# Kernel tuning notes

Measured on AMD Instinct MI355X. Metric: run time of the kernel, lower is better.

Reference implementation:

```python
"""Hybrid decoder trunk: DEPTH pre-norm residual layers over x (BATCH, SEQ, D_MODEL) -> (BATCH, SEQ, D_MODEL).
Even layers: one combined input projection feeding two parallel head groups, (A) sliding-window GQA with
learned per-head attention sinks and (B) differential attention. Their head outputs are concatenated and
passed through one output projection. Odd layers: (C) stick-breaking attention over all heads.
Every layer is followed by a gated FFN with a causal depthwise conv (width 3). One T5 relative-position bias
table (32 buckets x softmax heads) is shared by all layers and added to every softmax logit (A and B);
stick-breaking uses no positional encoding. A final RMSNorm is applied at the end.
"""
import math
import jax, jax.numpy as jnp
from jax import lax

D_MODEL = 1024
BATCH = 16
SEQ = 4096
DEPTH = 4

HEAD_DIM = 64
BLOCK = 128
A_HEADS = D_MODEL // (2 * HEAD_DIM)
A_KV_HEADS = 2
A_GROUP = A_HEADS // A_KV_HEADS
WINDOW = 128
B_HEADS = D_MODEL // (4 * HEAD_DIM)
B_VDIM = 2 * HEAD_DIM
C_HEADS = D_MODEL // HEAD_DIM
N_BUCKETS = 32
MAX_EXACT = N_BUCKETS // 2
MAX_DISTANCE = 128
SOFT_HEADS = A_HEADS + B_HEADS
A_Q = A_HEADS * HEAD_DIM
A_KV = A_KV_HEADS * HEAD_DIM
B_QK = B_HEADS * 2 * HEAD_DIM
B_V = B_HEADS * B_VDIM
EVEN_IN = A_Q + 2 * A_KV + 2 * B_QK + B_V
EVEN_OUT = A_Q + B_V
EVEN_SPLITS = [A_Q, A_Q + A_KV, A_Q + 2 * A_KV, A_Q + 2 * A_KV + B_QK, A_Q + 2 * A_KV + 2 * B_QK]
C_WIDTH = C_HEADS * HEAD_DIM
ODD_IN = 3 * C_WIDTH
D_FF = 2816
CONV_W = 3
N_EVEN = (DEPTH + 1) // 2
N_ODD = DEPTH // 2
EPS = 1e-6
SCALE = HEAD_DIM ** -0.5


def rms_norm(x, g):
    x32 = x.astype(jnp.float32)
    y = x32 * lax.rsqrt(jnp.mean(x32 * x32, axis=-1, keepdims=True) + EPS)
    return (y * g.astype(jnp.float32)).astype(x.dtype)


def t5_bucket(dist):
    """Causal T5 bucket of distance t - s (int32 >= 0 where used)."""
    n = jnp.maximum(dist, 0)
    nf = jnp.maximum(n, 1).astype(jnp.float32)
    large = MAX_EXACT + (jnp.log(nf / MAX_EXACT) / math.log(MAX_DISTANCE / MAX_EXACT)
                         * (N_BUCKETS - MAX_EXACT)).astype(jnp.int32)
    large = jnp.minimum(large, N_BUCKETS - 1)
    return jnp.where(n < MAX_EXACT, n, large)


def sliding_window_sink_attention(q, k, v, sinks, bias_table):
    """q: (B,S,A_HEADS,d); k,v: (B,S,A_KV_HEADS,d); sinks: (A_HEADS,). Returns (B,S,A_Q)."""
    bsz, seq = q.shape[:2]
    nb = seq // BLOCK
    qb = q.reshape(bsz, nb, BLOCK, A_KV_HEADS, A_GROUP, HEAD_DIM)

    def band(t):
        tb = t.reshape(bsz, nb, BLOCK, A_KV_HEADS, HEAD_DIM)
        prev = jnp.concatenate([jnp.zeros_like(tb[:, :1]), tb[:, :-1]], axis=1)
        return jnp.concatenate([prev, tb], axis=2)

    kb, vb = band(k), band(v)
    qi = jnp.arange(BLOCK)[:, None]
    kj = jnp.arange(2 * BLOCK)[None, :]
    dist = qi + BLOCK - kj
    in_window = (dist >= 0) & (dist < WINDOW)
    blk = jnp.arange(nb)[:, None, None]
    valid = in_window[None] & (blk * BLOCK - BLOCK + kj[None] >= 0)
    bias = bias_table[t5_bucket(dist)]
    bias = bias.reshape(BLOCK, 2 * BLOCK, A_KV_HEADS, A_GROUP).transpose(2, 3, 0, 1)
    s = jnp.einsum('bnqhgd,bnkhd->bnhgqk', qb, kb).astype(jnp.float32) * SCALE + bias
    s = jnp.where(valid[None, :, None, None], s, -jnp.inf)
    sink = sinks.astype(jnp.float32).reshape(A_KV_HEADS, A_GROUP)[None, None, :, :, None, None]
    m = jnp.maximum(jnp.max(s, axis=-1, keepdims=True), sink)
    p = jnp.exp(s - m)
    w = p / (jnp.sum(p, axis=-1, keepdims=True) + jnp.exp(sink - m))
    o = jnp.einsum('bnhgqk,bnkhd->bnqhgd', w.astype(v.dtype), vb)
    return o.reshape(bsz, seq, A_Q)


def differential_attention(q1, q2, k1, k2, v, lam, lambda_init, bias_table, gain):
    """q*,k*: (B,S,B_HEADS,d); v: (B,S,B_HEADS,2d). Causal; swept in query blocks. Returns (B,S,B_V)."""
    bsz, seq = q1.shape[:2]
    nb = seq // BLOCK
    kpos = jnp.arange(seq)

    def block(i):
        start = i * BLOCK
        qpos = start + jnp.arange(BLOCK)
        dist = qpos[:, None] - kpos[None, :]
        causal = dist >= 0
        bias = bias_table[t5_bucket(dist)].transpose(2, 0, 1)

        def probs(q, k):
            qb = lax.dynamic_slice_in_dim(q, start, BLOCK, axis=1)
            s = jnp.einsum('bqhd,bkhd->bhqk', qb, k).astype(jnp.float32) * SCALE + bias
            return jax.nn.softmax(jnp.where(causal, s, -jnp.inf), axis=-1)

        w = probs(q1, k1) - lam * probs(q2, k2)
        return jnp.einsum('bhqk,bkhe->bqhe', w.astype(v.dtype), v)

    o = lax.map(block, jnp.arange(nb))
    o = o.transpose(1, 0, 2, 3, 4).reshape(bsz, seq, B_HEADS, B_VDIM)
    o = rms_norm(o, gain) * (1.0 - lambda_init)
    return o.reshape(bsz, seq, B_V)


def stick_breaking_attention(q, k, v):
    """q,k,v: (B,S,C_HEADS,d). A[t,s] = beta_ts * prod_{s<j<t}(1-beta_tj), s < t. Returns (B,S,C_WIDTH)."""
    bsz, seq = q.shape[:2]
    nb = seq // BLOCK
    kpos = jnp.arange(seq)

    def block(i):
        start = i * BLOCK
        qb = lax.dynamic_slice_in_dim(q, start, BLOCK, axis=1)
        qpos = start + jnp.arange(BLOCK)
        strict = (qpos[:, None] - kpos[None, :]) > 0
        z = jnp.einsum('bqhd,bkhd->bhqk', qb, k).astype(jnp.float32) * SCALE
        log_beta = jax.nn.log_sigmoid(z)
        log_1m_beta = jnp.where(strict, log_beta - z, 0.0)
        later = lax.cumsum(log_1m_beta, axis=3, reverse=True) - log_1m_beta
        a = jnp.where(strict, jnp.exp(log_beta + later), 0.0)
        return jnp.einsum('bhqk,bkhd->bqhd', a.astype(v.dtype), v)

    o = lax.map(block, jnp.arange(nb))
    return o.transpose(1, 0, 2, 3, 4).reshape(bsz, seq, C_WIDTH)


def conv_gated_ffn(h, w_up, w_conv, b_conv, w_down):
    """h: (B,S,D). Up-projection -> causal depthwise conv (width 3) -> SiLU gate -> down-projection."""
    seq = h.shape[1]
    u = h @ w_up
    up = jnp.pad(u, ((0, 0), (CONV_W - 1, 0), (0, 0)))
    u = sum(up[:, tap:tap + seq] * w_conv[tap] for tap in range(CONV_W)) + b_conv
    gate, val = jnp.split(u, 2, axis=-1)
    return (jax.nn.silu(gate) * val) @ w_down


def setup_inputs(seed: int = 0) -> dict:
    key = jax.random.key(seed)
    ks = jax.random.split(key, 22)

    def nrm(k, shape, scale):
        return jax.random.normal(k, shape, jnp.float32) * scale

    return {
        "x": nrm(ks[0], (BATCH, SEQ, D_MODEL), 1.0),
        "rel_bias": nrm(ks[1], (N_BUCKETS, SOFT_HEADS), 0.5),
        "norm_mix": 1.0 + nrm(ks[2], (DEPTH, D_MODEL), 0.02),
        "norm_ffn": 1.0 + nrm(ks[3], (DEPTH, D_MODEL), 0.02),
        "norm_final": 1.0 + nrm(ks[4], (D_MODEL,), 0.02),
        "w_in_even": nrm(ks[5], (N_EVEN, D_MODEL, EVEN_IN), D_MODEL ** -0.5),
        "w_out_even": nrm(ks[6], (N_EVEN, EVEN_OUT, D_MODEL), EVEN_OUT ** -0.5),
        "sinks": nrm(ks[7], (N_EVEN, A_HEADS), 0.5),
        "lam_q1": nrm(ks[8], (N_EVEN, HEAD_DIM), 0.1),
        "lam_k1": nrm(ks[9], (N_EVEN, HEAD_DIM), 0.1),
        "lam_q2": nrm(ks[10], (N_EVEN, HEAD_DIM), 0.1),
        "lam_k2": nrm(ks[11], (N_EVEN, HEAD_DIM), 0.1),
        "diff_norm": 1.0 + nrm(ks[12], (N_EVEN, B_VDIM), 0.02),
        "w_in_odd": nrm(ks[13], (N_ODD, D_MODEL, ODD_IN), D_MODEL ** -0.5),
        "w_out_odd": nrm(ks[14], (N_ODD, C_WIDTH, D_MODEL), C_WIDTH ** -0.5),
        "ffn_up": nrm(ks[15], (DEPTH, D_MODEL, 2 * D_FF), D_MODEL ** -0.5),
        "ffn_conv": nrm(ks[16], (DEPTH, CONV_W, 2 * D_FF), CONV_W ** -0.5),
        "ffn_conv_b": nrm(ks[17], (DEPTH, 2 * D_FF), 0.02),
        "ffn_down": nrm(ks[18], (DEPTH, D_FF, D_MODEL), D_FF ** -0.5),
    }


def reference(x, rel_bias, norm_mix, norm_ffn, norm_final, w_in_even, w_out_even, sinks,
              lam_q1, lam_k1, lam_q2, lam_k2, diff_norm, w_in_odd, w_out_odd,
              ffn_up, ffn_conv, ffn_conv_b, ffn_down):
    bsz, seq = x.shape[:2]
    for layer in range(DEPTH):
        h = rms_norm(x, norm_mix[layer])
        if layer % 2 == 0:
            e = layer // 2
            proj = h @ w_in_even[e]
            aq, ak, av, bq, bk, bv = jnp.split(proj, EVEN_SPLITS, axis=-1)
            aq = aq.reshape(bsz, seq, A_HEADS, HEAD_DIM)
            ak = ak.reshape(bsz, seq, A_KV_HEADS, HEAD_DIM)
            av = av.reshape(bsz, seq, A_KV_HEADS, HEAD_DIM)
            oa = sliding_window_sink_attention(aq, ak, av, sinks[e], rel_bias[:, :A_HEADS])
            bq = bq.reshape(bsz, seq, B_HEADS, 2, HEAD_DIM)
            bk = bk.reshape(bsz, seq, B_HEADS, 2, HEAD_DIM)
            bv = bv.reshape(bsz, seq, B_HEADS, B_VDIM)
            lambda_init = 0.8 - 0.6 * math.exp(-0.3 * layer)
            lam = (jnp.exp(jnp.sum(lam_q1[e].astype(jnp.float32) * lam_k1[e].astype(jnp.float32)))
                   - jnp.exp(jnp.sum(lam_q2[e].astype(jnp.float32) * lam_k2[e].astype(jnp.float32)))
                   + lambda_init)
            ob = differential_attention(bq[..., 0, :], bq[..., 1, :], bk[..., 0, :], bk[..., 1, :], bv,
                                        lam, lambda_init, rel_bias[:, A_HEADS:], diff_norm[e])
            x = x + jnp.concatenate([oa, ob], axis=-1) @ w_out_even[e]
        else:
            o = layer // 2
            cq, ck, cv = jnp.split(h @ w_in_odd[o], 3, axis=-1)
            shp = (bsz, seq, C_HEADS, HEAD_DIM)
            oc = stick_breaking_attention(cq.reshape(shp), ck.reshape(shp), cv.reshape(shp))
            x = x + oc @ w_out_odd[o]
        h = rms_norm(x, norm_ffn[layer])
        x = x + conv_gated_ffn(h, ffn_up[layer], ffn_conv[layer], ffn_conv_b[layer], ffn_down[layer])
    return rms_norm(x, norm_final)
```

## Files before the change

kernel.hip:

```cpp
#include <hip/hip_runtime.h>
#include <hip/hip_cooperative_groups.h>
#include <cstdio>
#include <cstdint>
namespace cg = cooperative_groups;
namespace pg8 {
#define PG8_LAS __attribute__((address_space(3)))
typedef unsigned short bf16_t;
typedef short bf16x8 __attribute__((ext_vector_type(8)));
typedef float f32x4 __attribute__((ext_vector_type(4)));
typedef unsigned u32x4 __attribute__((ext_vector_type(4)));
constexpr int BM = 256, BK = 64, HALF = 128, HTB = HALF * BK * 2  , STAGE_BYTES = 8 * HTB, NXCD = 8, WGM = 8;

__host__ __device__ __forceinline__ int lds_byte(int r, int c) { const int st = (r >> 4) * 2 + (c >> 5), rr = r & 15, cc = c & 31, ob = rr * 64 + cc * 2; return st * 1024 + (ob ^ (((ob >> 9) & 1) << 5)); }
__host__ __device__ __forceinline__ void stage_rc(int b, int& R, int& C) { const int st = b / 1024, sb = b % 1024, swz = sb ^ (((sb >> 9) & 1) << 5); R = (st >> 1) * 16 + swz / 64; C = (st & 1) * 32 + (swz % 64) / 2; }
__host__ __device__ __forceinline__ int perm32(int rho) { const int n = rho >> 4, i = rho & 15; return 8 * (i >> 2) + 4 * n + (i & 3); }

struct Unit { int pm, pn; };
struct Gemm { const bf16_t* A; const bf16_t* Bt; int M, N, K; };

struct StaticOrder {
    int nM, nN, nwg, G, c;
    __host__ __device__ void init(int M, int N, int G_, int c_) { nM = M / BM; nN = N / BM; nwg = nM * nN; G = G_; c = c_; }
    __host__ __device__ bool next(int i, Unit& u) const {
        const long L = (long)i * G + c; if (L >= nwg) return false;
// ... 117 lines not shown
        if (wr == 1) PG8_BAR;
        PG8_WAIT_V(4); PG8_BAR;
        PG8_STAGE(PG8_SB(1, 0), cB + kstep, voffB); PG8_STAGE(PG8_SA(1, 0), cA + kstep, voffA); PG8_STAGE(PG8_SB(1, 1), cB + hstep + kstep, voffB);
        PG8_WAIT_V(6); PG8_BAR;
    }
    for (;;) {
        const bool has_next = S.next(ui + 1, nxt);
        const char* nA = has_next ? (const char*)g.A + (size_t)nxt.pm * tstep : cA; const char* nB = has_next ? (const char*)g.Bt + (size_t)nxt.pn * tstep : cB;
        for (int t = 0; t < nt; t += 2) {
            const bool last = (t == nt - 2);
            const char* a1 = cA + (size_t)(t + 1) * kstep;
            const char* a2 = last ? nA : cA + (size_t)(t + 2) * kstep; const char* b2 = last ? nB : cB + (size_t)(t + 2) * kstep;
            const char* a3 = a2 + kstep; const char* b3 = b2 + kstep;
            if (last && has_next) S.a_ready(nxt);
            if constexpr (SP2) {
            PG8_LDB(B0, 0, 0); PG8_LDB(B1, 0, 1); PG8_SCHED; PG8_LDA(At, 0, 0); PG8_STAGE(PG8_SA(1, 1), a1 + hstep, voffA);
            PG8_WAIT_V(8); PG8_WAIT_L(0); PG8_BAR; PG8_MMA(0, 0, At, B0); PG8_MMA(0, 1, At, B1); PG8_BAR; PG8_SCHED;
            PG8_LDA(At, 0, 1); PG8_STAGE(PG8_SB(0, 0), b2, voffB); PG8_STAGE(PG8_SB(0, 1), b2 + hstep, voffB); PG8_STAGE(PG8_SA(0, 0), a2, voffA);
            PG8_WAIT_V(8); PG8_WAIT_L(0); PG8_BAR; PG8_MMA(1, 0, At, B0); PG8_MMA(1, 1, At, B1); PG8_BAR; PG8_SCHED;
            PG8_LDB(B0, 1, 0); PG8_LDB(B1, 1, 1); PG8_SCHED; PG8_LDA(At, 1, 0); PG8_STAGE(PG8_SA(0, 1), a2 + hstep, voffA);
            PG8_WAIT_V(8); PG8_WAIT_L(0); PG8_BAR; PG8_MMA(0, 0, At, B0); PG8_MMA(0, 1, At, B1); PG8_BAR; PG8_SCHED;
            PG8_LDA(At, 1, 1); PG8_STAGE(PG8_SB(1, 0), b3, voffB); PG8_STAGE(PG8_SB(1, 1), b3 + hstep, voffB); PG8_STAGE(PG8_SA(1, 0), a3, voffA);
            PG8_WAIT_V(8); PG8_WAIT_L(0); PG8_BAR; PG8_MMA(1, 0, At, B0); PG8_MMA(1, 1, At, B1); PG8_BAR; PG8_SCHED;
            } else {
            PG8_LDB(B0, 0, 0); PG8_SCHED; PG8_LDA(At, 0, 0); PG8_STAGE(PG8_SA(1, 1), a1 + hstep, voffA);
            PG8_WAIT_L(8); PG8_BAR; PG8_WAIT_L(0); PG8_MMA(0, 0, At, B0); PG8_BAR; PG8_SCHED;
            PG8_LDB(B1, 0, 1); PG8_STAGE(PG8_SB(0, 0), b2, voffB);
            PG8_BAR; PG8_WAIT_L(0); PG8_MMA(0, 1, At, B1); PG8_BAR;
            PG8_LDA(At, 0, 1); PG8_STAGE(PG8_SA(0, 0), a2, voffA);
            PG8_BAR; PG8_WAIT_L(0); PG8_MMA(1, 0, At, B0); PG8_BAR; PG8_SCHED;
            PG8_STAGE(PG8_SB(0, 1), b2 + hstep, voffB);
            PG8_WAIT_V(6); PG8_BAR; PG8_MMA(1, 1, At, B1); PG8_BAR;
            PG8_LDB(B0, 1, 0); PG8_SCHED; PG8_LDA(At, 1, 0); PG8_STAGE(PG8_SA(0, 1), a2 + hstep, voffA);
            PG8_WAIT_L(8); PG8_BAR; PG8_WAIT_L(0); PG8_MMA(0, 0, At, B0); PG8_BAR; PG8_SCHED;
            PG8_LDB(B1, 1, 1); PG8_STAGE(PG8_SB(1, 0), b3, voffB);
            PG8_BAR; PG8_WAIT_L(0); PG8_MMA(0, 1, At, B1); PG8_BAR;
            PG8_LDA(At, 1, 1); PG8_STAGE(PG8_SA(1, 0), a3, voffA);
            PG8_BAR; PG8_WAIT_L(0); PG8_MMA(1, 0, At, B0); PG8_BAR; PG8_SCHED;
            PG8_STAGE(PG8_SB(1, 1), b3 + hstep, voffB);
            PG8_WAIT_V(6); PG8_BAR; PG8_MMA(1, 1, At, B1); PG8_BAR;
            }
        }
        if constexpr (ALIGN_EPI) { if (wr == 0) PG8_BAR; }
        if constexpr (!Epi::AFTER_DRAIN) { E(acc, cur, wr, wc, fr, fq); S.done(cur); }
        if (!has_next) break;
#pragma unroll
        for (int a = 0; a < 2; ++a)
#pragma unroll
            for (int b = 0; b < 2; ++b)
#pragma unroll
                for (int m = 0; m < 4; ++m)
#pragma unroll
                    for (int n = 0; n < 2; ++n) acc[a][b][m][n] = (f32x4){0.f, 0.f, 0.f, 0.f};
        cur = nxt; cA = nA; cB = nB; ++ui;
        if constexpr (ALIGN_EPI) { if (wr == 1) PG8_BAR; }
    }
    PG8_WAIT_V(0);
    if constexpr (!ALIGN_EPI) { if (wr == 0) PG8_BAR; }
    PG8_BAR;
    if constexpr (Epi::AFTER_DRAIN) { E.fused(acc, cur, wr, wc, fr, fq, lds, wid, lane); S.done(cur); }
#undef PG8_SA
#undef PG8_SB
#undef PG8_STAGE
#undef PG8_LDA
#undef PG8_LDB
#undef PG8_MMA
#undef PG8_WAIT_V
#undef PG8_WAIT_L
#undef PG8_BAR
#undef PG8_SCHED
}
}
namespace att {
#define ALAS __attribute__((address_space(3)))
typedef unsigned short bf16_t;
typedef short bf16x8 __attribute__((ext_vector_type(8)));
typedef float f32x16 __attribute__((ext_vector_type(16)));
typedef float f32x4 __attribute__((ext_vector_type(4)));
typedef unsigned u32x4 __attribute__((ext_vector_type(4)));
typedef unsigned u32x2 __attribute__((ext_vector_type(2)));
constexpr int KROW = 144;
constexpr int KBUF = 64 * KROW;
constexpr int VBUF = 128 * KROW;
constexpr int L_K = 0, L_V = 2 * KBUF, L_BT = L_V + 2 * VBUF, L_END = L_BT + 512;
constexpr float LOG2E = 1.4426950408889634f;
constexpr float QSCALE = 0.125f * 1.4426950408889634f;
#define CR(r) (((r) & 3) + 8 * ((r) >> 2))
__device__ __forceinline__ unsigned cvtpk(float lo, float hi) { unsigned r; asm volatile("v_cvt_pk_bf16_f32 %0, %1, %2" : "=v"(r) : "v"(lo), "v"(hi)); return r; }
__device__ __forceinline__ float ex2(float x) { return __builtin_amdgcn_exp2f(x); }
__device__ __forceinline__ float rcpf_(float x) { return __builtin_amdgcn_rcpf(x); }

template <int DV> struct Pref { u32x4 k; u32x4 v[DV / 64]; };

template <int DV> __device__ __forceinline__ void tile_load(Pref<DV>& pf, const bf16_t* Kp, const bf16_t* Vp, int pitch, int kt, int tid) {
    const int krow = tid >> 3, kc = (tid & 7) * 8;
    pf.k = *(const u32x4*)(Kp + (size_t)(kt * 64 + krow) * pitch + kc);
#pragma unroll
    for (int i = 0; i < DV / 64; ++i) { const int vrow = tid & 63, vc = ((tid >> 6) + 8 * i) * 8;
        pf.v[i] = *(const u32x4*)(Vp + (size_t)(kt * 64 + vrow) * pitch + vc); }
}
template <int DV> __device__ __forceinline__ void tile_store(const Pref<DV>& pf, ALAS unsigned char* kbuf, ALAS unsigned char* vbuf, int tid) {
    const int krow = tid >> 3, kc = (tid & 7) * 8;
    *(ALAS u32x4*)(kbuf + krow * KROW + kc * 2) = pf.k;
#pragma unroll
    for (int i = 0; i < DV / 64; ++i) { const int vrow = tid & 63, vc = ((tid >> 6) + 8 * i) * 8;
        const int kk = vrow & 15, pos = (vrow & ~15) + 8 * ((kk >> 2) & 1) + (kk & 3) + 4 * (kk >> 3);
        ALAS unsigned char* d = vbuf + vc * KROW + pos * 2;
#pragma unroll
        for (int j = 0; j < 8; ++j) { const unsigned w = pf.v[i][j >> 1]; *(ALAS unsigned short*)(d + j * KROW) = (unsigned short)((j & 1) ? (w >> 16) : (w & 0xffffu)); } }
}

template <int DV> __device__ __forceinline__ void pv_slab(const ALAS unsigned char* vbuf, int s, u32x4 w, f32x16 (&o)[DV / 32], int l32, int hi) {
    const bf16x8 pfr = __builtin_bit_cast(bf16x8, w);
#pragma unroll
    for (int db = 0; db < DV / 32; ++db) {
        const bf16x8 vf = *(const ALAS bf16x8*)(vbuf + (db * 32 + l32) * KROW + s * 32 + hi * 16);
        o[db] = __builtin_amdgcn_mfma_f32_32x32x16_bf16(vf, pfr, o[db], 0, 0, 0); }
    if (DV > 64) __builtin_amdgcn_sched_barrier(0);
}

template <int MODE, int DV, bool MASKED>
__device__ __forceinline__ void tile_compute(const ALAS unsigned char* kbuf, const ALAS unsigned char* vbuf, const bf16x8 (&qf)[4], f32x16 (&o)[DV / 32],
                                             float& st_m, float& st_l, int lim, const ALAS float* btab, float cbias, int lane) {
    const int l32 = lane & 31, hi = lane >> 5;
    if constexpr (MODE == 0) {
        f32x16 p0, p1;
#pragma unroll
        for (int r = 0; r < 16; ++r) { p0[r] = 0.f; p1[r] = 0.f; }
        { const ALAS unsigned char* kb = kbuf + l32 * KROW + hi * 16;
#pragma unroll
          for (int d0 = 0; d0 < 4; ++d0) {
              const bf16x8 k0 = *(const ALAS bf16x8*)(kb + d0 * 32);
              const bf16x8 k1 = *(const ALAS bf16x8*)(kb + 32 * KROW + d0 * 32);
              p0 = __builtin_amdgcn_mfma_f32_32x32x16_bf16(k0, qf[d0], p0, 0, 0, 0);
              p1 = __builtin_amdgcn_mfma_f32_32x32x16_bf16(k1, qf[d0], p1, 0, 0, 0); } }
        __builtin_amdgcn_sched_barrier(0);
#pragma unroll
        for (int r = 0; r < 16; ++r) {
            float a = rcpf_(1.0f + ex2(p0[r])), b = rcpf_(1.0f + ex2(p1[r]));
            if (MASKED) { a = (CR(r) < lim) ? a : 1.0f; b = (CR(r) + 32 < lim) ? b : 1.0f; }
            p0[r] = a; p1[r] = b; }
        float g[8], hs[8], pr[8];
#pragma unroll
        for (int i = 0; i < 4; ++i) { g[i] = (p0[4 * i] * p0[4 * i + 1]) * (p0[4 * i + 2] * p0[4 * i + 3]); g[4 + i] = (p1[4 * i] * p1[4 * i + 1]) * (p1[4 * i + 2] * p1[4 * i + 3]); }
#pragma unroll
        for (int i = 0; i < 8; ++i) { const float h = __shfl_xor(g[i], 32); pr[i] = g[i] * h; hs[i] = hi ? 1.0f : h; }
        float T = st_m;
#pragma unroll
        for (int i = 7; i >= 0; --i) {
            float R = hs[i] * T; T = T * pr[i];
            if (i >= 4) { const int b = 4 * (i - 4);
                float R2 = R * p1[b + 3]; p1[b + 3] = R - R2; float R1 = R2 * p1[b + 2]; p1[b + 2] = R2 - R1; float R0 = R1 * p1[b + 1]; p1[b + 1] = R1 - R0; p1[b] = R0 - R0 * p1[b]; }
            else { const int b = 4 * i;
                float R2 = R * p0[b + 3]; p0[b + 3] = R - R2; float R1 = R2 * p0[b + 2]; p0[b + 2] = R2 - R1; float R0 = R1 * p0[b + 1]; p0[b + 1] = R1 - R0; p0[b] = R0 - R0 * p0[b]; }
        }
        st_m = T;
        __builtin_amdgcn_sched_barrier(0);
#pragma unroll
        for (int s = 0; s < 4; ++s) {
            u32x4 w;
            if (s == 0) { w.x = cvtpk(p0[0], p0[1]); w.y = cvtpk(p0[2], p0[3]); w.z = cvtpk(p0[4], p0[5]); w.w = cvtpk(p0[6], p0[7]); }
            else if (s == 1) { w.x = cvtpk(p0[8], p0[9]); w.y = cvtpk(p0[10], p0[11]); w.z = cvtpk(p0[12], p0[13]); w.w = cvtpk(p0[14], p0[15]); }
            else if (s == 2) { w.x = cvtpk(p1[0], p1[1]); w.y = cvtpk(p1[2], p1[3]); w.z = cvtpk(p1[4], p1[5]); w.w = cvtpk(p1[6], p1[7]); }
            else { w.x = cvtpk(p1[8], p1[9]); w.y = cvtpk(p1[10], p1[11]); w.z = cvtpk(p1[12], p1[13]); w.w = cvtpk(p1[14], p1[15]); }
            pv_slab<DV>(vbuf, s, w, o, l32, hi);
        }
    } else {
        const float NEG = -__builtin_inff();
#pragma unroll
        for (int hk = 0; hk < 2; ++hk) {
            f32x16 p;
#pragma unroll
            for (int r = 0; r < 16; ++r) p[r] = 0.f;
            { const ALAS unsigned char* kb = kbuf + (32 * hk + l32) * KROW + hi * 16;
#pragma unroll
              for (int d0 = 0; d0 < 4; ++d0) { const bf16x8 k0 = *(const ALAS bf16x8*)(kb + d0 * 32); p = __builtin_amdgcn_mfma_f32_32x32x16_bf16(k0, qf[d0], p, 0, 0, 0); } }
            __builtin_amdgcn_sched_barrier(0);
            if (MASKED) {
#pragma unroll
                for (int r = 0; r < 16; ++r) {
                    const int d0 = lim - 32 * hk - CR(r);
                    const float b0 = btab[min(max(d0, 0), 127)];
                    const bool v0 = (MODE == 2) ? ((unsigned)d0 < 128u) : (d0 >= 0);
                    p[r] = v0 ? p[r] + b0 : NEG; }
            } else {
#pragma unroll
                for (int r = 0; r < 16; ++r) p[r] += cbias;
            }
            float mt = fmaxf(p[0], p[1]);
#pragma unroll
            for (int r = 2; r < 16; ++r) mt = fmaxf(mt, p[r]);
            mt = fmaxf(mt, __shfl_xor(mt, 32));
            if (__any(mt > st_m)) {
                const float mn = fmaxf(st_m, mt), f = ex2(st_m - mn);
                st_l *= f; st_m = mn;
#pragma unroll
                for (int db = 0; db < DV / 32; ++db)
#pragma unroll
                    for (int r = 0; r < 16; ++r) o[db][r] *= f;
            }
            float s = 0.f;
#pragma unroll
            for (int r = 0; r < 16; ++r) { p[r] = ex2(p[r] - st_m); s += p[r]; }
            st_l += s;
            __builtin_amdgcn_sched_barrier(0);
#pragma unroll
            for (int s2 = 0; s2 < 2; ++s2) {
                u32x4 w; w.x = cvtpk(p[8 * s2], p[8 * s2 + 1]); w.y = cvtpk(p[8 * s2 + 2], p[8 * s2 + 3]); w.z = cvtpk(p[8 * s2 + 4], p[8 * s2 + 5]); w.w = cvtpk(p[8 * s2 + 6], p[8 * s2 + 7]);
                pv_slab<DV>(vbuf, 2 * hk + s2, w, o, l32, hi);
            }
        }
    }
}

template <int MODE, int DV>
__device__ __forceinline__ void attn_core(const bf16_t* Qp, const bf16_t* Kp, const bf16_t* Vp, int pitch, int q0, int kt0, int nt, int dir,
                                          ALAS unsigned char* lds, f32x16 (&o)[DV / 32], float& st_m, float& st_l) {
    int tid_ = threadIdx.x; asm volatile("" : "+v"(tid_));
    const int tid = tid_, lane = tid & 63, l32 = lane & 31, hi = lane >> 5, wid = __builtin_amdgcn_readfirstlane(tid >> 6);
    const int qw = q0 + 32 * wid, t = qw + l32;
    const ALAS float* btab = (const ALAS float*)(lds + L_BT);
    bf16x8 qf[4];
#pragma unroll
    for (int d0 = 0; d0 < 4; ++d0) qf[d0] = *(const bf16x8*)(Qp + (size_t)t * pitch + d0 * 16 + hi * 8);
#pragma unroll
    for (int db = 0; db < DV / 32; ++db)
#pragma unroll
        for (int r = 0; r < 16; ++r) o[db][r] = 0.f;
    st_m = (MODE == 0) ? 1.0f : -1e30f; st_l = 0.f;
    Pref<DV> pf;
    tile_load<DV>(pf, Kp, Vp, pitch, kt0, tid);
    tile_store<DV>(pf, lds + L_K, lds + L_V, tid);
    __syncthreads();
    const float cbias = (MODE == 1) ? btab[127] : 0.f;
    for (int it = 0; it < nt; ++it) {
        const int kt = kt0 + dir * it, cur = it & 1, kbase = kt * 64;
        if (it + 1 < nt) tile_load<DV>(pf, Kp, Vp, pitch, kt + dir, tid);
        const ALAS unsigned char* kb = lds + L_K + cur * KBUF; const ALAS unsigned char* vb = lds + L_V + cur * VBUF;
        const int lim = t - kbase - 4 * hi;
        if (MODE == 0) {
            if (kbase <= qw + 31) { if (kbase + 63 >= qw) tile_compute<0, DV, true>(kb, vb, qf, o, st_m, st_l, lim, btab, cbias, lane); else tile_compute<0, DV, false>(kb, vb, qf, o, st_m, st_l, lim, btab, cbias, lane); }
        } else if (MODE == 1) {
            if (kbase <= qw + 31) { if (qw - (kbase + 63) < 113) tile_compute<1, DV, true>(kb, vb, qf, o, st_m, st_l, lim, btab, cbias, lane); else tile_compute<1, DV, false>(kb, vb, qf, o, st_m, st_l, lim, btab, cbias, lane); }
        } else {
            if (kbase <= qw + 31 && kbase + 63 >= qw - 127) tile_compute<2, DV, true>(kb, vb, qf, o, st_m, st_l, lim, btab, cbias, lane);
        }
        if (it + 1 < nt) tile_store<DV>(pf, lds + L_K + (cur ^ 1) * KBUF, lds + L_V + (cur ^ 1) * VBUF, tid);
        if (MODE == 0) {
            if (!__syncthreads_or(st_m != 0.0f)) break;
        } else __syncthreads();
    }
}
template <int DV> __device__ __forceinline__ void store_ot(const f32x16 (&o)[DV / 32], bf16_t* orow, int hi) {
#pragma unroll
    for (int db = 0; db < DV / 32; ++db)
#pragma unroll
        for (int rg = 0; rg < 4; ++rg) { u32x2 w; w.x = cvtpk(o[db][4 * rg], o[db][4 * rg + 1]); w.y = cvtpk(o[db][4 * rg + 2], o[db][4 * rg + 3]);
            *(u32x2*)(orow + 32 * db + 8 * rg + 4 * hi) = w; }
}
}
#ifndef REP_INPROJ
#define REP_INPROJ 1
#endif
#ifndef REP_DIFF
#define REP_DIFF 1
#endif
#ifndef REP_SWA
#define REP_SWA 1
#endif
#ifndef REP_SB
#define REP_SB 1
#endif
#ifndef REP_UP
#define REP_UP 1
#endif
#ifndef REP_CONV
#define REP_CONV 1
#endif
#ifndef PH_DIFF
#define PH_DIFF 1
#endif
#ifndef PH_SWA
#define PH_SWA 1
#endif
#ifndef PH_SB
#define PH_SB 1
#endif
#ifndef PH_CONV
#define PH_CONV 1
#endif
#define LAS __attribute__((address_space(3)))
typedef unsigned short bf16;
typedef float f32x4 __attribute__((ext_vector_type(4)));
typedef unsigned v4u __attribute__((ext_vector_type(4)));
typedef unsigned v2u __attribute__((ext_vector_type(2)));
constexpr int NWAVES = 8;
constexpr int SEQ = 4096, NB = 16, MTOK = NB * SEQ, DM = 1024, DFF = 2816, DUP = 2 * DFF;
constexpr int EVEN_IN = 2304, ODD_IN = 3072;
constexpr size_t MiB = 1u << 20;
constexpr size_t WS_SSQ = 1 * MiB;
constexpr size_t WS_WINE = 8 * MiB, WS_WOUTE = 17 * MiB, WS_WINO = 21 * MiB, WS_WOUTO = 33 * MiB, WS_WUP = 37 * MiB, WS_WDN = 81 * MiB;
constexpr size_t WS_XB = 104 * MiB, WS_R = 232 * MiB;
constexpr size_t WS_PROJ = WS_R, WS_AO = WS_R + 384 * MiB, WS_U = WS_R, WS_G = WS_R + 352 * MiB;
constexpr int LDS_BYTES = 147456;
constexpr int HALF_ROWS = MTOK / 2;

struct Args {
    const float* x; const float* rel_bias; const float* norm_mix; const float* norm_ffn; const float* norm_final;
    const float* w_in_even; const float* w_out_even; const float* sinks; const float* lam_q1; const float* lam_k1; const float* lam_q2; const float* lam_k2;
    const float* diff_norm; const float* w_in_odd; const float* w_out_odd; const float* ffn_up; const float* ffn_conv; const float* ffn_conv_b; const float* ffn_down;
    float* out; unsigned char* ws;
};

__device__ const unsigned char T5B[128] = {0, 1, 2, 3, 4, 5, 6, 7, 8, 9, 10, 11, 12, 13, 14, 15, 16, 16, 16, 17, 17, 18, 18, 18, 19, 19, 19, 20, 20, 20, 20, 21, 21, 21, 21, 22, 22, 22, 22, 22, 23, 23, 23, 23, 23, 23, 24, 24, 24, 24, 24, 24, 25, 25, 25, 25, 25, 25, 25, 26, 26, 26, 26, 26, 26, 26, 26, 27, 27, 27, 27, 27, 27, 27, 27, 27, 27, 28, 28, 28, 28, 28, 28, 28, 28, 28, 28, 29, 29, 29, 29, 29, 29, 29, 29, 29, 29, 29, 29, 30, 30, 30, 30, 30, 30, 30, 30, 30, 30, 30, 30, 30, 30, 31, 31, 31, 31, 31, 31, 31, 31, 31, 31, 31, 31, 31, 31, 31};

__device__ __forceinline__ float wave_sum(float v) {
#pragma unroll
    for (int o = 1; o < 64; o <<= 1) v += __shfl_xor(v, o);
    return v;
}
__device__ __forceinline__ unsigned f2bf(float f) { unsigned u = __builtin_bit_cast(unsigned, f); return (u + 0x7fffu + ((u >> 16) & 1u)) >> 16; }
__device__ __forceinline__ unsigned pk2(float lo, float hi) { return f2bf(lo) | (f2bf(hi) << 16); }

__device__ __forceinline__ void transpose_item(const float* W, int K, int N, bf16* WT, const float* gk, int a0, int a1, int b0, int b1, float cs, LAS float* scr, int item, int lane) {
    const int nblk = N / 32, kb = item / nblk, nb = item % nblk, k0 = 64 * kb, n0 = 32 * nb;
    const int nn = n0 + (lane & 31);
    const float csc = ((nn >= a0 && nn < a1) || (nn >= b0 && nn < b1)) ? cs : 1.0f;
#pragma unroll 8
    for (int i = 0; i < 32; ++i) { const int kk = 2 * i + (lane >> 5); const float gv = gk ? gk[k0 + kk] : 1.0f; scr[kk * 33 + (lane & 31)] = W[(size_t)(k0 + kk) * N + nn] * (gv * csc); }
    asm volatile("s_waitcnt lgkmcnt(0)" ::: "memory");
    const int c = lane & 7;
#pragma unroll
    for (int j = 0; j < 4; ++j) { const int n = (lane >> 3) + 8 * j; const LAS float* s = scr + (8 * c) * 33 + n;
        v4u o; o.x = pk2(s[0 * 33], s[1 * 33]); o.y = pk2(s[2 * 33], s[3 * 33]); o.z = pk2(s[4 * 33], s[5 * 33]); o.w = pk2(s[6 * 33], s[7 * 33]);
        *(v4u*)(WT + (size_t)(n0 + n) * K + k0 + 8 * c) = o; }
    asm volatile("s_waitcnt lgkmcnt(0)" ::: "memory");
}

__global__ void __launch_bounds__(NWAVES * 64, 2) mega_fwd(Args a) {
    extern __shared__ __attribute__((aligned(16))) unsigned char lds_raw[];
    cg::grid_group grid = cg::this_grid();
    LAS unsigned char* lds = (LAS unsigned char*)lds_raw;
    const int tid = threadIdx.x, lane = tid & 63, wave = __builtin_amdgcn_readfirstlane(tid >> 6);
    const int G = gridDim.x, bx = blockIdx.x;
    const int gw = bx * NWAVES + wave, NGW = G * NWAVES;
    unsigned char* ws = a.ws;
    float* ssq = (float*)(ws + WS_SSQ);
    bf16* xb = (bf16*)(ws + WS_XB);
    bf16* proj = (bf16*)(ws + WS_PROJ);
    bf16* ao = (bf16*)(ws + WS_AO);
    bf16* ubuf = (bf16*)(ws + WS_U);
    bf16* gbuf = (bf16*)(ws + WS_G);

    {
        LAS float* scr = (LAS float*)(lds + wave * 16384);
        constexpr int I_INE = 16 * (EVEN_IN / 32), I_OUT = 16 * 32, I_INO = 16 * (ODD_IN / 32), I_UP = 16 * (DUP / 32), I_DN = (DFF / 64) * 32;
        constexpr int NITEMS = 2 * I_INE + 2 * I_OUT + 2 * I_INO + 2 * I_OUT + 4 * I_UP + 4 * I_DN;
        for (int it = gw; it < NITEMS; it += NGW) {
            int r = it;
            if (r < 2 * I_INE) { const int e = r / I_INE; r -= e * I_INE;
                transpose_item(a.w_in_even + (size_t)e * DM * EVEN_IN, DM, EVEN_IN, (bf16*)(ws + WS_WINE) + (size_t)e * EVEN_IN * DM, a.norm_mix + (2 * e) * DM, 0, 512, 768, 1280, att::QSCALE, scr, r, lane); continue; }
            r -= 2 * I_INE;
            if (r < 2 * I_OUT) { const int e = r / I_OUT; r -= e * I_OUT;
                transpose_item(a.w_out_even + (size_t)e * DM * DM, DM, DM, (bf16*)(ws + WS_WOUTE) + (size_t)e * DM * DM, nullptr, 0, 0, 0, 0, 1.f, scr, r, lane); continue; }
            r -= 2 * I_OUT;
            if (r < 2 * I_INO) { const int e = r / I_INO; r -= e * I_INO;
                transpose_item(a.w_in_odd + (size_t)e * DM * ODD_IN, DM, ODD_IN, (bf16*)(ws + WS_WINO) + (size_t)e * ODD_IN * DM, a.norm_mix + (2 * e + 1) * DM, 0, 1024, 0, 0, att::QSCALE, scr, r, lane); continue; }
            r -= 2 * I_INO;
            if (r < 2 * I_OUT) { const int e = r / I_OUT; r -= e * I_OUT;
                transpose_item(a.w_out_odd + (size_t)e * DM * DM, DM, DM, (bf16*)(ws + WS_WOUTO) + (size_t)e * DM * DM, nullptr, 0, 0, 0, 0, 1.f, scr, r, lane); continue; }
            r -= 2 * I_OUT;
            if (r < 4 * I_UP) { const int e = r / I_UP; r -= e * I_UP;
                transpose_item(a.ffn_up + (size_t)e * DM * DUP, DM, DUP, (bf16*)(ws + WS_WUP) + (size_t)e * DUP * DM, a.norm_ffn + e * DM, 0, 0, 0, 0, 1.f, scr, r, lane); continue; }
            r -= 4 * I_UP;
            { const int e = r / I_DN; r -= e * I_DN;
                transpose_item(a.ffn_down + (size_t)e * DFF * DM, DFF, DM, (bf16*)(ws + WS_WDN) + (size_t)e * DM * DFF, nullptr, 0, 0, 0, 0, 1.f, scr, r, lane); }
        }
        for (int m = gw; m < MTOK; m += NGW) {
            const f32x4* xr = (const f32x4*)(a.x + (size_t)m * DM) + lane; f32x4 v[4]; float s = 0.f;
#pragma unroll
            for (int j = 0; j < 4; ++j) { v[j] = xr[64 * j]; s += (v[j][0] * v[j][0] + v[j][1] * v[j][1]) + (v[j][2] * v[j][2] + v[j][3] * v[j][3]); }
            s = wave_sum(s);
            v2u* o8 = (v2u*)(xb + (size_t)m * DM) + lane;
#pragma unroll
            for (int j = 0; j < 4; ++j) { v2u w; w.x = pk2(v[j][0], v[j][1]); w.y = pk2(v[j][2], v[j][3]); o8[64 * j] = w; }
            if (lane < 16) ssq[(size_t)m * 16 + lane] = (lane == 0) ? s : 0.f;
        }
    }
    grid.sync();

    for (int layer = 0; layer < 4; ++layer) {
        const int e = layer >> 1; const bool even = (layer & 1) == 0;
        const float* xold = (layer == 0) ? a.x : a.out;
        {
            const int N = even ? EVEN_IN : ODD_IN;
            const bf16* wt = even ? (const bf16*)(ws + WS_WINE) + (size_t)e * EVEN_IN * DM : (const bf16*)(ws + WS_WINO) + (size_t)e * ODD_IN * DM;
            pg8::Gemm g{xb, wt, MTOK, N, DM}; pg8::StaticOrder S; S.init(MTOK, N, G, bx);
            pg8::EpiScaleBf16 E{proj, N, ssq};
            for (int rep_ = 0; rep_ < REP_INPROJ; ++rep_)
            pg8::gemm_phase<pg8::EpiScaleBf16, pg8::StaticOrder, true, true>(lds, g, S, E);
        }
        grid.sync();
        if (even) {
            int tq = threadIdx.x; asm volatile("" : "+v"(tq)); const int tid = tq, lane = tq & 63, l32 = lane & 31, hi = lane >> 5;
            float lam, one_m_li;
            { const float li = (layer == 0) ? 0.2f : 0.47071301839f;
              const float s1 = wave_sum(a.lam_q1[e * 64 + lane] * a.lam_k1[e * 64 + lane]), s2 = wave_sum(a.lam_q2[e * 64 + lane] * a.lam_k2[e * 64 + lane]);
              lam = __expf(s1) - __expf(s2) + li; lam = __builtin_bit_cast(float, __builtin_amdgcn_readfirstlane(__builtin_bit_cast(int, lam))); one_m_li = 1.0f - li; }
            LAS float* btab = (LAS float*)(lds + att::L_BT);

#if PH_DIFF
            for (int rep_ = 0; rep_ < REP_DIFF; ++rep_)
            for (int uidx = bx; uidx < 1024; uidx += G) {
                const int j = uidx >> 8, c = uidx & 255, bh = c >> 2, s = c & 3, b = bh >> 2, h = bh & 3;
                const int qb = (j == 0) ? s : (j == 1) ? 7 - s : (j == 2) ? 8 + s : 15 - s;
                if (tid < 128) btab[tid] = a.rel_bias[T5B[tid] * 12 + 8 + h] * att::LOG2E;
                const bf16* base = proj + (size_t)b * SEQ * EVEN_IN;
                const int q0 = qb * 256, nt = 4 * qb + 4, t = q0 + 32 * wave + l32;
                att::f32x16 o2[4]; float m2, l2; LAS unsigned* o1s = (LAS unsigned*)(lds + 57344 + wave * 8192) + lane;
                { float m1, l1;
                  att::attn_core<1, 128>(base + 768 + h * 128, base + 1280 + h * 128, base + 1792 + h * 128, EVEN_IN, q0, 0, nt, 1, lds, o2, m1, l1);
                  const float inv = __builtin_amdgcn_rcpf(l1 + __shfl_xor(l1, 32));
#pragma unroll
                  for (int db = 0; db < 4; ++db)
#pragma unroll
                      for (int k = 0; k < 8; ++k) o1s[(db * 8 + k) * 64] = att::cvtpk(o2[db][2 * k] * inv, o2[db][2 * k + 1] * inv); }
                att::attn_core<1, 128>(base + 768 + h * 128 + 64, base + 1280 + h * 128 + 64, base + 1792 + h * 128, EVEN_IN, q0, 0, nt, 1, lds, o2, m2, l2);
                { const float inv = lam * __builtin_amdgcn_rcpf(l2 + __shfl_xor(l2, 32)); float ss = 0.f;
#pragma unroll
                  for (int db = 0; db < 4; ++db)
#pragma unroll
                      for (int r = 0; r < 16; ++r) { const unsigned w = o1s[(db * 8 + (r >> 1)) * 64]; const float a1 = __uint_as_float((r & 1) ? (w & 0xffff0000u) : (w << 16));
                          const float v = a1 - inv * o2[db][r]; o2[db][r] = v; ss += v * v; }
                  ss += __shfl_xor(ss, 32);
                  const float rs = __builtin_amdgcn_rsqf(ss * (1.0f / 128.0f) + 1e-6f) * one_m_li;
                  const float* gn = a.diff_norm + e * 128;
#pragma unroll
                  for (int db = 0; db < 4; ++db)
#pragma unroll
                      for (int rg = 0; rg < 4; ++rg) { const f32x4 gv = *(const f32x4*)(gn + 32 * db + 8 * rg + 4 * hi);
#pragma unroll
                          for (int k = 0; k < 4; ++k) o2[db][4 * rg + k] *= rs * gv[k]; } }
                att::store_ot<128>(o2, ao + ((size_t)b * SEQ + t) * DM + 512 + h * 128, hi);
            }
#endif
#if PH_SWA
            for (int rep_ = 0; rep_ < REP_SWA; ++rep_)
            for (int uidx = bx; uidx < 2048; uidx += G) {
                const int qb = uidx & 15, qh = (uidx >> 4) & 7, b = uidx >> 7, kvh = qh >> 2;
                if (tid < 128) btab[tid] = a.rel_bias[T5B[tid] * 12 + qh] * att::LOG2E;
                const bf16* base = proj + (size_t)b * SEQ * EVEN_IN;
                const int q0 = qb * 256, t = q0 + 32 * wave + l32;
                const int kt0 = (qb * 4 - 2 > 0) ? qb * 4 - 2 : 0, nt = qb * 4 + 4 - kt0;
                att::f32x16 o[2]; float m, l;
                att::attn_core<2, 64>(base + qh * 64, base + 512 + kvh * 64, base + 640 + kvh * 64, EVEN_IN, q0, kt0, nt, 1, lds, o, m, l);
                const float sk = a.sinks[e * 8 + qh] * att::LOG2E;
                const float inv = __builtin_amdgcn_rcpf(l + __shfl_xor(l, 32) + __builtin_amdgcn_exp2f(sk - m));
#pragma unroll
                for (int db = 0; db < 2; ++db)
#pragma unroll
                    for (int r = 0; r < 16; ++r) o[db][r] *= inv;
                att::store_ot<64>(o, ao + ((size_t)b * SEQ + t) * DM + qh * 64, hi);
            }
#endif
        } else {
#if PH_SB
            int tq = threadIdx.x; asm volatile("" : "+v"(tq)); const int lane = tq & 63, l32 = lane & 31, hi = lane >> 5;
            for (int rep_ = 0; rep_ < REP_SB; ++rep_)
            for (int uidx = bx; uidx < 4096; uidx += G) {
                const int bh = uidx & 255, qb = 15 - (uidx >> 8), b = bh >> 4, h = bh & 15;
                const bf16* base = proj + (size_t)b * SEQ * ODD_IN;
                const int q0 = qb * 256, nt = 4 * qb + 4, t = q0 + 32 * wave + l32;
                att::f32x16 o[2]; float P, dummy;
                att::attn_core<0, 64>(base + h * 64, base + 1024 + h * 64, base + 2048 + h * 64, ODD_IN, q0, nt - 1, nt, -1, lds, o, P, dummy);
                att::store_ot<64>(o, ao + ((size_t)b * SEQ + t) * DM + h * 64, hi);
            }
#endif
        }
        grid.sync();
        {
            const bf16* wt = even ? (const bf16*)(ws + WS_WOUTE) + (size_t)e * DM * DM : (const bf16*)(ws + WS_WOUTO) + (size_t)e * DM * DM;
            pg8::Gemm g{ao, wt, MTOK, DM, DM}; pg8::StaticOrder S; S.init(MTOK, DM, G, bx);
            pg8::EpiResid E{xold, a.out, xb, ssq};
            pg8::gemm_phase<pg8::EpiResid, pg8::StaticOrder, true, true>(lds, g, S, E);
        }
        grid.sync();
        const bf16* wup = (const bf16*)(ws + WS_WUP) + (size_t)layer * DUP * DM;
        const bf16* wdn = (const bf16*)(ws + WS_WDN) + (size_t)layer * DM * DFF;
        for (int half = 0; half < 2; ++half) {
            const size_t r0 = (size_t)half * HALF_ROWS;
            {
                pg8::Gemm g{xb + r0 * DM, wup, HALF_ROWS, DUP, DM}; pg8::StaticOrder S; S.init(HALF_ROWS, DUP, G, bx);
                pg8::EpiScaleBf16 E{ubuf, DUP, ssq + r0 * 16};
                for (int rep_ = 0; rep_ < REP_UP; ++rep_)
                pg8::gemm_phase<pg8::EpiScaleBf16, pg8::StaticOrder, true, true>(lds, g, S, E);
            }
            grid.sync();
#if PH_CONV
            {
                const float* cw = a.ffn_conv + (size_t)layer * 3 * DUP; const float* cb = a.ffn_conv_b + (size_t)layer * DUP;
                constexpr int NCC = 6, NRC = HALF_ROWS / 32;
                int tq = threadIdx.x; asm volatile("" : "+v"(tq)); const int lane = tq & 63;
                for (int rep_ = 0; rep_ < REP_CONV; ++rep_)
                for (int it = gw; it < NCC * NRC; it += NGW) {
                    const int cc = it % NCC, rc = it / NCC, cgp = cc * 64 + lane;
                    if (cgp < DFF / 8) {
                        const int col = cgp * 8, row0 = rc * 32;
                        float wg[3][8], wv[3][8], bg[8], bv[8];
#pragma unroll
                        for (int tp = 0; tp < 3; ++tp)
#pragma unroll
                            for (int k = 0; k < 8; k += 4) { const f32x4 t1 = *(const f32x4*)(cw + tp * DUP + col + k), t2 = *(const f32x4*)(cw + tp * DUP + DFF + col + k);
#pragma unroll
                                for (int q = 0; q < 4; ++q) { wg[tp][k + q] = t1[q]; wv[tp][k + q] = t2[q]; } }
#pragma unroll
                        for (int k = 0; k < 8; k += 4) { const f32x4 t1 = *(const f32x4*)(cb + col + k), t2 = *(const f32x4*)(cb + DFF + col + k);
#pragma unroll
                            for (int q = 0; q < 4; ++q) { bg[k + q] = t1[q]; bv[k + q] = t2[q]; } }
                        float g2[8], g1[8], v2[8], v1[8];
                        const bool head = (row0 % SEQ) == 0;
                        {
                            v4u a2 = {0, 0, 0, 0}, a1 = {0, 0, 0, 0}, c2 = {0, 0, 0, 0}, c1 = {0, 0, 0, 0};
                            if (!head) { const bf16* up = ubuf + (size_t)(row0 - 2) * DUP + col; a2 = *(const v4u*)up; c2 = *(const v4u*)(up + DFF); a1 = *(const v4u*)(up + DUP); c1 = *(const v4u*)(up + DUP + DFF); }
#pragma unroll
                            for (int k = 0; k < 8; ++k) { const int sh = (k & 1) * 16;
                                g2[k] = __uint_as_float(((a2[k >> 1] >> sh) & 0xffffu) << 16); g1[k] = __uint_as_float(((a1[k >> 1] >> sh) & 0xffffu) << 16);
                                v2[k] = __uint_as_float(((c2[k >> 1] >> sh) & 0xffffu) << 16); v1[k] = __uint_as_float(((c1[k >> 1] >> sh) & 0xffffu) << 16); }
                        }
                        for (int r = 0; r < 32; ++r) {
                            const bf16* up = ubuf + (size_t)(row0 + r) * DUP + col;
                            const v4u a0 = *(const v4u*)up, c0 = *(const v4u*)(up + DFF);
                            float res[8];
#pragma unroll
                            for (int k = 0; k < 8; ++k) { const int sh = (k & 1) * 16;
                                const float g0 = __uint_as_float(((a0[k >> 1] >> sh) & 0xffffu) << 16), v0 = __uint_as_float(((c0[k >> 1] >> sh) & 0xffffu) << 16);
                                const float gg = bg[k] + wg[0][k] * g2[k] + wg[1][k] * g1[k] + wg[2][k] * g0;
                                const float vv = bv[k] + wv[0][k] * v2[k] + wv[1][k] * v1[k] + wv[2][k] * v0;
                                const float sg = gg * __builtin_amdgcn_rcpf(1.0f + __builtin_amdgcn_exp2f(-gg * att::LOG2E));
                                res[k] = sg * vv; g2[k] = g1[k]; g1[k] = g0; v2[k] = v1[k]; v1[k] = v0; }
                            v4u w; w.x = pk2(res[0], res[1]); w.y = pk2(res[2], res[3]); w.z = pk2(res[4], res[5]); w.w = pk2(res[6], res[7]);
                            *(v4u*)(gbuf + (size_t)(row0 + r) * DFF + col) = w;
                        }
                    }
                }
            }
#endif
            grid.sync();
            {
                pg8::Gemm g{gbuf, wdn, HALF_ROWS, DM, DFF}; pg8::StaticOrder S; S.init(HALF_ROWS, DM, G, bx);
                pg8::EpiResid E{a.out + r0 * DM, a.out + r0 * DM, xb + r0 * DM, ssq + r0 * 16};
                pg8::gemm_phase<pg8::EpiResid, pg8::StaticOrder, true, true>(lds, g, S, E);
            }
            if (half == 1) grid.sync();
        }
    }
    { int tq = threadIdx.x; asm volatile("" : "+v"(tq)); const int lane = tq & 63;
    for (int m = gw; m < MTOK; m += NGW) {
        f32x4* xr = (f32x4*)(a.out + (size_t)m * DM) + lane; f32x4 v[4]; float s = 0.f;
#pragma unroll
        for (int j = 0; j < 4; ++j) { v[j] = xr[64 * j]; s += (v[j][0] * v[j][0] + v[j][1] * v[j][1]) + (v[j][2] * v[j][2] + v[j][3] * v[j][3]); }
        s = wave_sum(s);
        const float rs = __builtin_amdgcn_rsqf(s * (1.0f / DM) + 1e-6f);
#pragma unroll
        for (int j = 0; j < 4; ++j) { const f32x4 gv = *((const f32x4*)a.norm_final + lane + 64 * j); xr[64 * j] = v[j] * rs * gv; }
    } }
}

extern "C" void kernel_launch(void* const* d_in, const int* in_sizes, int n_in, void* d_out, int out_size, void* d_ws, size_t ws_size, hipStream_t stream) {
    static int grid = 0;
    if (grid == 0) {
        int dev = 0, cus = 0, per_cu = 0;
        (void)hipGetDevice(&dev);
        (void)hipDeviceGetAttribute(&cus, hipDeviceAttributeMultiprocessorCount, dev);
        (void)hipFuncSetAttribute((const void*)mega_fwd, hipFuncAttributeMaxDynamicSharedMemorySize, LDS_BYTES);
        (void)hipOccupancyMaxActiveBlocksPerMultiprocessor(&per_cu, (const void*)mega_fwd, NWAVES * 64, LDS_BYTES);
        if (per_cu < 1) per_cu = 1;
        grid = cus * per_cu;
        if (n_in != 19 || ws_size < 1024 * MiB) fprintf(stderr, "kernel_launch: unexpected n_in %d / ws %zu\n", n_in, ws_size);
    }
    Args a{};
    a.x = (const float*)d_in[0]; a.rel_bias = (const float*)d_in[1]; a.norm_mix = (const float*)d_in[2]; a.norm_ffn = (const float*)d_in[3]; a.norm_final = (const float*)d_in[4];
    a.w_in_even = (const float*)d_in[5]; a.w_out_even = (const float*)d_in[6]; a.sinks = (const float*)d_in[7]; a.lam_q1 = (const float*)d_in[8]; a.lam_k1 = (const float*)d_in[9];
    a.lam_q2 = (const float*)d_in[10]; a.lam_k2 = (const float*)d_in[11]; a.diff_norm = (const float*)d_in[12]; a.w_in_odd = (const float*)d_in[13]; a.w_out_odd = (const float*)d_in[14];
    a.ffn_up = (const float*)d_in[15]; a.ffn_conv = (const float*)d_in[16]; a.ffn_conv_b = (const float*)d_in[17]; a.ffn_down = (const float*)d_in[18];
    a.out = (float*)d_out; a.ws = (unsigned char*)d_ws;
    void* args[] = {&a};
    hipError_t err = hipLaunchCooperativeKernel((const void*)mega_fwd, dim3(grid), dim3(NWAVES * 64), args, LDS_BYTES, stream);
    if (err != hipSuccess) fprintf(stderr, "kernel_launch: cooperative launch failed: %s (grid %d)\n", hipGetErrorString(err), grid);
}
```

Measured before the change: 11.94 ms.

## Replace cooperative grid.sync with hierarchical per-XCD atomic barrier

Swaps the cooperative-groups grid.sync calls between phases for a custom two-level barrier. Blocks first count arrivals within their XCD, then one representative per XCD synchronises at a global counter, with generation counters and a spin timeout fallback. This is meant to cut the global-atomic contention and latency of a flat grid barrier over many workgroups. It adds risk from relaxed atomics, manual fences, LDS-cached counts and a timeout path that could break the barrier silently.

```diff
diff --git a/kernel.hip b/kernel.hip
--- a/kernel.hip
+++ b/kernel.hip
@@ -443,7 +443,7 @@
 constexpr size_t WS_WINE = 8 * MiB, WS_WOUTE = 17 * MiB, WS_WINO = 21 * MiB, WS_WOUTO = 33 * MiB, WS_WUP = 37 * MiB, WS_WDN = 81 * MiB;
 constexpr size_t WS_XB = 104 * MiB, WS_R = 232 * MiB;
 constexpr size_t WS_PROJ = WS_R, WS_AO = WS_R + 384 * MiB, WS_U = WS_R, WS_G = WS_R + 352 * MiB;
-constexpr int LDS_BYTES = 147456;
+constexpr int LDS_BYTES = 147456, LDS_MISC = 139264;
 constexpr int HALF_ROWS = MTOK / 2;
 
 struct Args {
@@ -476,6 +476,74 @@
         v4u o; o.x = pk2(s[0 * 33], s[1 * 33]); o.y = pk2(s[2 * 33], s[3 * 33]); o.z = pk2(s[4 * 33], s[5 * 33]); o.w = pk2(s[6 * 33], s[7 * 33]);
         *(v4u*)(WT + (size_t)(n0 + n) * K + k0 + 8 * c) = o; }
     asm volatile("s_waitcnt lgkmcnt(0)" ::: "memory");
+}
+
+#define XB_TMO      128
+#define XB_XCNT(j)  (256  + 64 * (j))
+#define XB_XSUB(j)  (1280 + 64 * (j))
+#define XB_XGEN(j)  (2304 + 64 * (j))
+#define XB_TOP      3328
+#define XB_TOPGEN   3392
+#define XCD_BAR_WORDS 3456
+#define XB_SPIN_CAP (1u << 18)
+
+__device__ __forceinline__ unsigned xb_ld(unsigned* p)              { return __hip_atomic_load(p, __ATOMIC_RELAXED, __HIP_MEMORY_SCOPE_AGENT); }
+__device__ __forceinline__ unsigned xb_add(unsigned* p, unsigned v) { return __hip_atomic_fetch_add(p, v, __ATOMIC_RELAXED, __HIP_MEMORY_SCOPE_AGENT); }
+__device__ __forceinline__ unsigned xb_xcc_id() { return (unsigned)__builtin_amdgcn_s_getreg((3 << 11) | 20) & 0xFu; }
+#define XB_SPIN(cond, bar) do { unsigned _sp = 0; while (cond) { __builtin_amdgcn_s_sleep(1); \
+    if ((++_sp & 255u) == 0u) { if (xb_ld(&(bar)[XB_TMO])) break; if (_sp > XB_SPIN_CAP) { atomicAdd(&(bar)[XB_TMO], 1u); break; } } } } while (0)
+
+struct XcdBarrier {
+    unsigned* bar; unsigned x;
+    volatile LAS unsigned* st;
+};
+
+__device__ __forceinline__ XcdBarrier xcd_barrier_post(unsigned* bar, volatile LAS unsigned* st) {
+    XcdBarrier b; b.bar = bar; b.x = xb_xcc_id(); b.st = st;
+    if (threadIdx.x == 0) (void)xb_add(&bar[XB_XCNT(b.x)], 1u);
+    return b;
+}
+__device__ __forceinline__ void xcd_barrier_complete(unsigned* bar, unsigned x, unsigned& nloc, unsigned& nx) {
+    const unsigned G = gridDim.x * gridDim.y * gridDim.z;
+    unsigned sum, cnt, mine, sp = 0u;
+    for (;;) {
+        sum = 0u; cnt = 0u; mine = 0u;
+#pragma unroll
+        for (unsigned j = 0; j < 16; ++j) { const unsigned c = xb_ld(&bar[XB_XCNT(j)]); sum += c; cnt += (c > 0u) ? 1u : 0u; mine = (j == x) ? c : mine; }
+        if (sum == G) break;
+        __builtin_amdgcn_s_sleep(1);
+        if ((++sp & 255u) == 0u) { if (xb_ld(&bar[XB_TMO])) break; if (sp > XB_SPIN_CAP) { atomicAdd(&bar[XB_TMO], 1u); break; } }
+    }
+    nloc = mine > 0u ? mine : 1u; nx = cnt > 0u ? cnt : 1u;
+}
+
+__device__ __forceinline__ void xcd_barrier(const XcdBarrier& b) {
+    asm volatile("s_waitcnt vmcnt(0)" ::: "memory");
+    __syncthreads();
+    if (threadIdx.x == 0) {
+        unsigned* bar = b.bar;
+        __builtin_amdgcn_s_waitcnt(0);
+        unsigned nloc = b.st[0], nx = b.st[1];
+        if (nloc == 0u) { xcd_barrier_complete(bar, b.x, nloc, nx); b.st[0] = nloc; b.st[1] = nx; }
+        const unsigned old = xb_add(&bar[XB_XSUB(b.x)], 1u);
+        const unsigned gen = old / nloc;
+        if (old + 1u == (gen + 1u) * nloc) {
+            __builtin_amdgcn_fence(__ATOMIC_RELEASE, "agent");
+            asm volatile("s_waitcnt vmcnt(0)" ::: "memory");
+            const unsigned og = xb_add(&bar[XB_TOP], 1u);
+            const unsigned tg = og / nx;
+            if (og + 1u == (tg + 1u) * nx) xb_add(&bar[XB_TOPGEN], 1u);
+            else XB_SPIN(xb_ld(&bar[XB_TOPGEN]) == tg, bar);
+            __builtin_amdgcn_fence(__ATOMIC_ACQUIRE, "agent");
+            xb_add(&bar[XB_XGEN(b.x)], 1u);
+            asm volatile("s_waitcnt vmcnt(0)" ::: "memory");
+        } else {
+            XB_SPIN(xb_ld(&bar[XB_XGEN(b.x)]) == gen, bar);
+            __builtin_amdgcn_fence(__ATOMIC_ACQUIRE, "agent");
+            asm volatile("s_waitcnt vmcnt(0)" ::: "memory");
+        }
+    }
+    __syncthreads();
 }
 
 __global__ void __launch_bounds__(NWAVES * 64, 2) mega_fwd(Args a) {
@@ -493,6 +561,8 @@
     bf16* ubuf = (bf16*)(ws + WS_U);
     bf16* gbuf = (bf16*)(ws + WS_G);
 
+    if (bx == 0) for (int i = tid; i < XCD_BAR_WORDS; i += NWAVES * 64) ((unsigned*)ws)[i] = 0u;
+    if (tid < 2) ((LAS unsigned*)(lds + LDS_MISC))[tid] = 0u;
     {
         LAS float* scr = (LAS float*)(lds + wave * 16384);
         constexpr int I_INE = 16 * (EVEN_IN / 32), I_OUT = 16 * 32, I_INO = 16 * (ODD_IN / 32), I_UP = 16 * (DUP / 32), I_DN = (DFF / 64) * 32;
@@ -529,6 +599,7 @@
         }
     }
     grid.sync();
+    const XcdBarrier xbar = xcd_barrier_post((unsigned*)ws, (volatile LAS unsigned*)(lds + LDS_MISC));
 
     for (int layer = 0; layer < 4; ++layer) {
         const int e = layer >> 1; const bool even = (layer & 1) == 0;
@@ -541,7 +612,7 @@
             for (int rep_ = 0; rep_ < REP_INPROJ; ++rep_)
             pg8::gemm_phase<pg8::EpiScaleBf16, pg8::StaticOrder, true, true>(lds, g, S, E);
         }
-        grid.sync();
+        xcd_barrier(xbar);
         if (even) {
             int tq = threadIdx.x; asm volatile("" : "+v"(tq)); const int tid = tq, lane = tq & 63, l32 = lane & 31, hi = lane >> 5;
             float lam, one_m_li;
@@ -618,14 +689,14 @@
             }
 #endif
         }
-        grid.sync();
+        xcd_barrier(xbar);
         {
             const bf16* wt = even ? (const bf16*)(ws + WS_WOUTE) + (size_t)e * DM * DM : (const bf16*)(ws + WS_WOUTO) + (size_t)e * DM * DM;
             pg8::Gemm g{ao, wt, MTOK, DM, DM}; pg8::StaticOrder S; S.init(MTOK, DM, G, bx);
             pg8::EpiResid E{xold, a.out, xb, ssq};
             pg8::gemm_phase<pg8::EpiResid, pg8::StaticOrder, true, true>(lds, g, S, E);
         }
-        grid.sync();
+        xcd_barrier(xbar);
         const bf16* wup = (const bf16*)(ws + WS_WUP) + (size_t)layer * DUP * DM;
         const bf16* wdn = (const bf16*)(ws + WS_WDN) + (size_t)layer * DM * DFF;
         for (int half = 0; half < 2; ++half) {
@@ -636,7 +707,7 @@
                 for (int rep_ = 0; rep_ < REP_UP; ++rep_)
                 pg8::gemm_phase<pg8::EpiScaleBf16, pg8::StaticOrder, true, true>(lds, g, S, E);
             }
-            grid.sync();
+            xcd_barrier(xbar);
 #if PH_CONV
             {
                 const float* cw = a.ffn_conv + (size_t)layer * 3 * DUP; const float* cb = a.ffn_conv_b + (size_t)layer * DUP;
@@ -686,13 +757,13 @@
                 }
             }
 #endif
-            grid.sync();
+            xcd_barrier(xbar);
             {
                 pg8::Gemm g{gbuf, wdn, HALF_ROWS, DM, DFF}; pg8::StaticOrder S; S.init(HALF_ROWS, DM, G, bx);
                 pg8::EpiResid E{a.out + r0 * DM, a.out + r0 * DM, xb + r0 * DM, ssq + r0 * 16};
                 pg8::gemm_phase<pg8::EpiResid, pg8::StaticOrder, true, true>(lds, g, S, E);
             }
-            if (half == 1) grid.sync();
+            if (half == 1) xcd_barrier(xbar);
         }
     }
     { int tq = threadIdx.x; asm volatile("" : "+v"(tq)); const int lane = tq & 63;
```

After: 11.54 ms. 1.03x faster.
